# Optimization experiments

Measured on AMD Instinct MI355X. Metric: run time of the kernel, lower is better.

The kernel has to match this reference:

```python
"""Hybrid bidirectional encoder trunk with parallel head groups and DeepNorm post-normalisation.

Per layer l (DEPTH layers):
  u = x @ W_in[l]                           single combined input projection, columns partitioned as
      [q | i | f_fwd | f_bwd | g | fourier]  (HGRN2 group: 8 heads x 128; Fourier group: 4 channel groups x 256)
  HGRN2 group: bidirectional gated linear recurrence with state expansion (chunkwise), per head
      f_t = lb + (1 - lb) * sigmoid(z_t), S_t = diag(f_t) S_{t-1} + (1 - f_t) outer i_t, o_t = S_t^T q_t
      one scan per direction with its own forget gate / lower bound, directions summed,
      then per-head RMSNorm times swish output gate.
  Fourier group: Re(FFT2) over (positions, group channels) per channel group (orthonormal scaling).
  mix = concat(hgrn2_out, fourier_out) @ W_out[l]
  h = LayerNorm(alpha * x + mix);  x = LayerNorm(alpha * h + SwiGLU(h))
Inputs: x (BATCH, SEQ, D_MODEL) float32 plus weights; output (BATCH, SEQ, D_MODEL).
"""
import math
import jax, jax.numpy as jnp
from jax import lax

D_MODEL = 2048
BATCH = 1
SEQ = 8192
DEPTH = 1

MIX_WIDTH = D_MODEL
HGRN_WIDTH = MIX_WIDTH // 2
HGRN_DK = 128
HGRN_HEADS = HGRN_WIDTH // HGRN_DK
HGRN_DV = HGRN_WIDTH // HGRN_HEADS
FOURIER_WIDTH = MIX_WIDTH - HGRN_WIDTH
FOURIER_GROUPS = 4
FOURIER_GDIM = FOURIER_WIDTH // FOURIER_GROUPS
CHUNK = 64
D_FF = int(math.ceil((8 * D_MODEL / 3) / 256) * 256)
PROJ_WIDTH = 5 * HGRN_WIDTH + FOURIER_WIDTH
DEEPNORM_ALPHA = (2.0 * DEPTH) ** 0.25
DEEPNORM_BETA = (8.0 * DEPTH) ** -0.25
LN_EPS = 1e-5
RMS_EPS = 1e-6


def _layernorm(x, g, b):
    xf = x.astype(jnp.float32)
    mu = jnp.mean(xf, axis=-1, keepdims=True)
    var = jnp.mean(jnp.square(xf - mu), axis=-1, keepdims=True)
    y = (xf - mu) * lax.rsqrt(var + LN_EPS) * g.astype(jnp.float32) + b.astype(jnp.float32)
    return y.astype(x.dtype)


def _chunk_recurrence(q, k, v, logf):
    """Chunkwise form of S_t = diag(f_t) S_{t-1} + k_t outer v_t, o_t = S_t^T q_t.
    q, k, logf: (B, T, H, K); v: (B, T, H, V); all float32. Returns (B, T, H, V)."""
    B, T, H, K = q.shape
    V = v.shape[-1]
    N = T // CHUNK
    qc = q.reshape(B, N, CHUNK, H, K)
    kc = k.reshape(B, N, CHUNK, H, K)
    vc = v.reshape(B, N, CHUNK, H, V)
    bcum = jnp.cumsum(logf.reshape(B, N, CHUNK, H, K), axis=2)
    b_last = bcum[:, :, -1:]
    q_dec = qc * jnp.exp(bcum)
    k_inv = kc * jnp.exp(-bcum)
    k_end = kc * jnp.exp(b_last - bcum)
    scores = jnp.einsum('bnthk,bnshk->bnhts', q_dec, k_inv)
    tri = jnp.tril(jnp.ones((CHUNK, CHUNK), dtype=bool))
    scores = jnp.where(tri, scores, 0.0)
    o_intra = jnp.einsum('bnhts,bnshv->bnthv', scores, vc)
    d_state = jnp.einsum('bnshk,bnshv->bnhkv', k_end, vc)
    decay = jnp.exp(b_last[:, :, 0])

    def step(S, inp):
        d, ds = inp
        return d[..., None] * S + ds, S

    S0 = jnp.zeros((B, H, K, V), dtype=q.dtype)
    _, S_prev = lax.scan(step, S0, (jnp.moveaxis(decay, 1, 0), jnp.moveaxis(d_state, 1, 0)))
    S_prev = jnp.moveaxis(S_prev, 0, 1)
    o_inter = jnp.einsum('bnthk,bnhkv->bnthv', q_dec, S_prev)
    return (o_intra + o_inter).reshape(B, T, H, V)


def _forget(z, lb):
    """f = lb + (1 - lb) * sigmoid(z); returns (log f, 1 - f) in float32."""
    f = lb + (1.0 - lb) * jax.nn.sigmoid(z.astype(jnp.float32))
    return jnp.log(f), 1.0 - f


def _hgrn2_group(q_raw, i_raw, zf, zb, g_raw, lb_f, lb_b, g_norm):
    B, T, _ = q_raw.shape
    shp_k = (B, T, HGRN_HEADS, HGRN_DK)
    shp_v = (B, T, HGRN_HEADS, HGRN_DV)
    q = jax.nn.silu(q_raw.astype(jnp.float32)).reshape(shp_k)
    v = i_raw.astype(jnp.float32).reshape(shp_v)
    logf_f, k_f = _forget(zf, lb_f)
    logf_b, k_b = _forget(zb, lb_b)
    o_fwd = _chunk_recurrence(q, k_f.reshape(shp_k), v, logf_f.reshape(shp_k))
    flip = lambda a: jnp.flip(a, axis=1)
    o_bwd = flip(_chunk_recurrence(flip(q), flip(k_b.reshape(shp_k)), flip(v), flip(logf_b.reshape(shp_k))))
    o = o_fwd + o_bwd
    o = o * lax.rsqrt(jnp.mean(jnp.square(o), axis=-1, keepdims=True) + RMS_EPS) * g_norm.astype(jnp.float32)
    o = o * jax.nn.silu(g_raw.astype(jnp.float32)).reshape(shp_v)
    return o.reshape(B, T, HGRN_WIDTH).astype(q_raw.dtype)


def _fourier_group(u):
    B, T, _ = u.shape
    ug = u.astype(jnp.float32).reshape(B, T, FOURIER_GROUPS, FOURIER_GDIM)
    y = jnp.real(jnp.fft.fft2(ug, axes=(1, 3), norm='ortho'))
    return y.reshape(B, T, FOURIER_WIDTH).astype(u.dtype)


def setup_inputs(seed: int = 0) -> dict:
    key = jax.random.key(seed)
    ks = jax.random.split(key, 16)
    f32 = jnp.float32
    x = jax.random.normal(ks[0], (BATCH, SEQ, D_MODEL), f32)
    ln_emb_g = 1.0 + 0.02 * jax.random.normal(ks[1], (D_MODEL,), f32)
    ln_emb_b = 0.02 * jax.random.normal(ks[2], (D_MODEL,), f32)
    w_in = jax.random.normal(ks[3], (DEPTH, D_MODEL, PROJ_WIDTH), f32) * D_MODEL ** -0.5
    lb_fwd_logits = 0.5 * jax.random.normal(ks[4], (DEPTH + 1, HGRN_WIDTH), f32)
    lb_bwd_logits = 0.5 * jax.random.normal(ks[5], (DEPTH + 1, HGRN_WIDTH), f32)
    g_norm = 1.0 + 0.02 * jax.random.normal(ks[6], (DEPTH, HGRN_DV), f32)
    w_out = jax.random.normal(ks[7], (DEPTH, MIX_WIDTH, D_MODEL), f32) * (MIX_WIDTH ** -0.5 * DEEPNORM_BETA)
    ln1_g = 1.0 + 0.02 * jax.random.normal(ks[8], (DEPTH, D_MODEL), f32)
    ln1_b = 0.02 * jax.random.normal(ks[9], (DEPTH, D_MODEL), f32)
    w_gate = jax.random.normal(ks[10], (DEPTH, D_MODEL, D_FF), f32) * D_MODEL ** -0.5
    w_up = jax.random.normal(ks[11], (DEPTH, D_MODEL, D_FF), f32) * D_MODEL ** -0.5
    w_down = jax.random.normal(ks[12], (DEPTH, D_FF, D_MODEL), f32) * (D_FF ** -0.5 * DEEPNORM_BETA)
    ln2_g = 1.0 + 0.02 * jax.random.normal(ks[13], (DEPTH, D_MODEL), f32)
    ln2_b = 0.02 * jax.random.normal(ks[14], (DEPTH, D_MODEL), f32)
    return {"x": x, "ln_emb_g": ln_emb_g, "ln_emb_b": ln_emb_b, "w_in": w_in,
            "lb_fwd_logits": lb_fwd_logits, "lb_bwd_logits": lb_bwd_logits, "g_norm": g_norm,
            "w_out": w_out, "ln1_g": ln1_g, "ln1_b": ln1_b, "w_gate": w_gate, "w_up": w_up,
            "w_down": w_down, "ln2_g": ln2_g, "ln2_b": ln2_b}


def reference(x, ln_emb_g, ln_emb_b, w_in, lb_fwd_logits, lb_bwd_logits, g_norm,
              w_out, ln1_g, ln1_b, w_gate, w_up, w_down, ln2_g, ln2_b):
    lb_fwd_all = jnp.cumsum(jax.nn.softmax(lb_fwd_logits.astype(jnp.float32), axis=0), axis=0)
    lb_bwd_all = jnp.cumsum(jax.nn.softmax(lb_bwd_logits.astype(jnp.float32), axis=0), axis=0)
    h = _layernorm(x, ln_emb_g, ln_emb_b)
    W = HGRN_WIDTH
    for l in range(DEPTH):
        u = h @ w_in[l]
        q_raw = u[..., 0 * W:1 * W]
        i_raw = u[..., 1 * W:2 * W]
        zf = u[..., 2 * W:3 * W]
        zb = u[..., 3 * W:4 * W]
        g_raw = u[..., 4 * W:5 * W]
        u_four = u[..., 5 * W:5 * W + FOURIER_WIDTH]
        o_hgrn = _hgrn2_group(q_raw, i_raw, zf, zb, g_raw, lb_fwd_all[l], lb_bwd_all[l], g_norm[l])
        o_four = _fourier_group(u_four)
        mix = jnp.concatenate([o_hgrn, o_four], axis=-1) @ w_out[l]
        h = _layernorm(DEEPNORM_ALPHA * h + mix, ln1_g[l], ln1_b[l])
        ffn = (jax.nn.silu(h @ w_gate[l]) * (h @ w_up[l])) @ w_down[l]
        h = _layernorm(DEEPNORM_ALPHA * h + ffn, ln2_g[l], ln2_b[l])
    return h
```

## Files before the change

kernel.hip:

```cpp
#include <hip/hip_runtime.h>
#include <hip/hip_cooperative_groups.h>
#include <cstdio>
#include <cstdint>
namespace cg = cooperative_groups;

#ifndef N_LAUNCH_MODE
#define N_LAUNCH_MODE 1
#endif

#define LAS __attribute__((address_space(3)))
typedef _Float16 h16;
typedef _Float16 h16x8 __attribute__((ext_vector_type(8)));
typedef _Float16 h16x4 __attribute__((ext_vector_type(4)));
typedef _Float16 h16x2 __attribute__((ext_vector_type(2)));
typedef short s16x8 __attribute__((ext_vector_type(8)));
typedef float f32x4 __attribute__((ext_vector_type(4)));
typedef float f32x2 __attribute__((ext_vector_type(2)));
typedef unsigned u32x4 __attribute__((ext_vector_type(4)));
typedef unsigned u32x2 __attribute__((ext_vector_type(2)));

constexpr int T = 8192, D = 2048, PW = 6144, FF = 5632, HW = 1024;
constexpr float ALPHA = 1.189207115002721f;
constexpr float LN_EPS = 1e-5f, RMS_EPS = 1e-6f;
constexpr size_t MiB = 1ull << 20;
// ... 55 lines not shown
#pragma unroll
    for (int i = 0; i < 2; ++i) { int R, C; stage_rc(tid * 16 + i * 8192, R, C); const int Rb = Epi::PERM ? ((R & ~31) + perm32(R & 31)) : R;
        voffA[i] = (unsigned)(R * K + C) * 2u; voffB[i] = (unsigned)(Rb * K + C) * 2u; }
    const size_t kstep = (size_t)(BK * 2);
    const size_t hstep = (size_t)HALF * K * 2;
    const size_t tstep = 2 * hstep;
    const unsigned ldsw = (unsigned)wid * 1024u;
    const int aoff = lds_byte(wr * 64 + fr, fq * 8), boff = lds_byte(wc * 32 + fr, fq * 8);
#define PG8_SA(b, h) (((b) * 2 + (h)) * HTB)
#define PG8_SB(b, h) ((4 + (b) * 2 + (h)) * HTB)
#define PG8_STAGE(bufoff, gbase, voff) do { _Pragma("unroll") for (int _i = 0; _i < 2; ++_i) \
        __builtin_amdgcn_global_load_lds((const unsigned*)((const char*)(gbase) + (voff)[_i]), (LAS unsigned*)(lds + (bufoff) + ldsw + _i * 8192), 16, 0, 0); } while (0)
#define PG8_LDA(dst, b, h) do { _Pragma("unroll") for (int m = 0; m < 4; ++m) _Pragma("unroll") for (int k = 0; k < 2; ++k) dst[m][k] = *(const LAS h16x8*)(lds + PG8_SA(b, h) + aoff + m * 2048 + k * 1024); } while (0)
#define PG8_LDB(dst, b, h) do { _Pragma("unroll") for (int n = 0; n < 2; ++n) _Pragma("unroll") for (int k = 0; k < 2; ++k) dst[n][k] = *(const LAS h16x8*)(lds + PG8_SB(b, h) + boff + n * 2048 + k * 1024); } while (0)
#define PG8_MMA(ai, bj, At, Bt) do { __builtin_amdgcn_s_setprio(1); _Pragma("unroll") for (int m = 0; m < 4; ++m) _Pragma("unroll") for (int n = 0; n < 2; ++n) _Pragma("unroll") for (int k = 0; k < 2; ++k) \
        acc[ai][bj][m][n] = __builtin_amdgcn_mfma_f32_16x16x32_f16(Bt[n][k], At[m][k], acc[ai][bj][m][n], 0, 0, 0); __builtin_amdgcn_s_setprio(0); } while (0)
#define PG8_WAIT_V(n) asm volatile("s_waitcnt vmcnt(" #n ")" ::: "memory")
#define PG8_WAIT_L(n) asm volatile("s_waitcnt lgkmcnt(" #n ")" ::: "memory")
#define PG8_BAR __builtin_amdgcn_s_barrier()
#define PG8_SCHED __builtin_amdgcn_sched_barrier(0)
    Unit cur, nxt; int ui = 0;
    if (!S.next(0, cur)) return;
    f32x4 acc[2][2][4][2];
#pragma unroll
    for (int a = 0; a < 2; ++a)
#pragma unroll
        for (int b = 0; b < 2; ++b)
#pragma unroll
            for (int m = 0; m < 4; ++m)
#pragma unroll
                for (int n = 0; n < 2; ++n) acc[a][b][m][n] = (f32x4){0.f, 0.f, 0.f, 0.f};
    h16x8 At[4][2], B0[2][2], B1[2][2];
    const char* cA = (const char*)g.A + (size_t)cur.pm * tstep; const char* cB = (const char*)g.Bt + (size_t)cur.pn * tstep;
    PG8_STAGE(PG8_SB(0, 0), cB, voffB); PG8_STAGE(PG8_SA(0, 0), cA, voffA); PG8_STAGE(PG8_SB(0, 1), cB + hstep, voffB); PG8_STAGE(PG8_SA(0, 1), cA + hstep, voffA);
    if (wr == 1) PG8_BAR;
    PG8_WAIT_V(4); PG8_BAR;
    PG8_STAGE(PG8_SB(1, 0), cB + kstep, voffB); PG8_STAGE(PG8_SA(1, 0), cA + kstep, voffA); PG8_STAGE(PG8_SB(1, 1), cB + hstep + kstep, voffB);
    PG8_WAIT_V(6); PG8_BAR;
    for (;;) {
        const bool has_next = S.next(ui + 1, nxt);
        const char* nA = has_next ? (const char*)g.A + (size_t)nxt.pm * tstep : cA; const char* nB = has_next ? (const char*)g.Bt + (size_t)nxt.pn * tstep : cB;
        for (int t = 0; t < nt; t += 2) {
            const bool last = (t == nt - 2);
            const char* a1 = cA + (size_t)(t + 1) * kstep;
            const char* a2 = last ? nA : cA + (size_t)(t + 2) * kstep; const char* b2 = last ? nB : cB + (size_t)(t + 2) * kstep;
            const char* a3 = a2 + kstep; const char* b3 = b2 + kstep;
            PG8_LDB(B0, 0, 0); PG8_SCHED; PG8_LDA(At, 0, 0); PG8_STAGE(PG8_SA(1, 1), a1 + hstep, voffA);
            PG8_WAIT_L(8); PG8_BAR; PG8_WAIT_L(0); PG8_MMA(0, 0, At, B0); PG8_BAR; PG8_SCHED;
            PG8_LDB(B1, 0, 1); PG8_STAGE(PG8_SB(0, 0), b2, voffB);
            PG8_BAR; PG8_WAIT_L(0); PG8_MMA(0, 1, At, B1); PG8_BAR;
            PG8_LDA(At, 0, 1); PG8_STAGE(PG8_SA(0, 0), a2, voffA);
            PG8_BAR; PG8_WAIT_L(0); PG8_MMA(1, 0, At, B0); PG8_BAR; PG8_SCHED;
            PG8_STAGE(PG8_SB(0, 1), b2 + hstep, voffB);
            PG8_WAIT_V(6); PG8_BAR; PG8_MMA(1, 1, At, B1); PG8_BAR;
            PG8_LDB(B0, 1, 0); PG8_SCHED; PG8_LDA(At, 1, 0); PG8_STAGE(PG8_SA(0, 1), a2 + hstep, voffA);
            PG8_WAIT_L(8); PG8_BAR; PG8_WAIT_L(0); PG8_MMA(0, 0, At, B0); PG8_BAR; PG8_SCHED;
            PG8_LDB(B1, 1, 1); PG8_STAGE(PG8_SB(1, 0), b3, voffB);
            PG8_BAR; PG8_WAIT_L(0); PG8_MMA(0, 1, At, B1); PG8_BAR;
            PG8_LDA(At, 1, 1); PG8_STAGE(PG8_SA(1, 0), a3, voffA);
            PG8_BAR; PG8_WAIT_L(0); PG8_MMA(1, 0, At, B0); PG8_BAR; PG8_SCHED;
            PG8_STAGE(PG8_SB(1, 1), b3 + hstep, voffB);
            PG8_WAIT_V(6); PG8_BAR; PG8_MMA(1, 1, At, B1); PG8_BAR;
        }
        E(acc, cur, wr, wc, fr, fq);
        if (!has_next) break;
#pragma unroll
        for (int a = 0; a < 2; ++a)
#pragma unroll
            for (int b = 0; b < 2; ++b)
#pragma unroll
                for (int m = 0; m < 4; ++m)
#pragma unroll
                    for (int n = 0; n < 2; ++n) acc[a][b][m][n] = (f32x4){0.f, 0.f, 0.f, 0.f};
        cur = nxt; cA = nA; cB = nB; ++ui;
    }
    PG8_WAIT_V(0);
    if (wr == 0) PG8_BAR;
    PG8_BAR;
#undef PG8_SA
#undef PG8_SB
#undef PG8_STAGE
#undef PG8_LDA
#undef PG8_LDB
#undef PG8_MMA
#undef PG8_WAIT_V
#undef PG8_WAIT_L
#undef PG8_BAR
#undef PG8_SCHED
}

struct EpiU {
    static constexpr bool PERM = true;
    h16* ubase;
    __device__ __forceinline__ void operator()(const f32x4 (&acc)[2][2][4][2], const Unit& u, int wr, int wc, int fr, int fq) const {
        const int row0 = u.pm * BM + wr * 64 + fr; int colt = u.pn * BM; const int blk = colt >> 10; colt &= 1023;
        const int dblk = blk == 4 ? 5 : (blk == 5 ? 4 : blk);
        h16* base = ubase + (size_t)dblk * UBLK; const bool act = (blk == 0) || (blk == 4);
        const int col0 = colt + wc * 32 + 8 * fq;
#pragma unroll
        for (int ai = 0; ai < 2; ++ai)
#pragma unroll
            for (int m = 0; m < 4; ++m) { h16* rowp = base + (size_t)(row0 + ai * HALF + m * 16) * 1024 + col0;
#pragma unroll
                for (int bj = 0; bj < 2; ++bj) { f32x4 v0 = acc[ai][bj][m][0], v1 = acc[ai][bj][m][1];
                    if (act) {
#pragma unroll
                        for (int j = 0; j < 4; ++j) { v0[j] = silu_f(v0[j]); v1[j] = silu_f(v1[j]); } }
                    u32x4 w; w.x = pkh(v0[0], v0[1]); w.y = pkh(v0[2], v0[3]); w.z = pkh(v1[0], v1[1]); w.w = pkh(v1[2], v1[3]);
                    *(u32x4*)(rowp + bj * HALF) = w; } }
    }
};
struct EpiRes {
    static constexpr bool PERM = false;
    float* Y; const h16* H;
    __device__ __forceinline__ void operator()(const f32x4 (&acc)[2][2][4][2], const Unit& u, int wr, int wc, int fr, int fq) const {
        const int row0 = u.pm * BM + wr * 64 + fr, col0 = u.pn * BM + wc * 32 + 4 * fq;
#pragma unroll
        for (int ai = 0; ai < 2; ++ai)
#pragma unroll
            for (int m = 0; m < 4; ++m) { const size_t ro = (size_t)(row0 + ai * HALF + m * 16) * D + col0;
#pragma unroll
                for (int bj = 0; bj < 2; ++bj)
#pragma unroll
                    for (int n = 0; n < 2; ++n) { const h16x4 hv = *(const h16x4*)(H + ro + bj * HALF + n * 16);
                        f32x4 y = acc[ai][bj][m][n]; y[0] += ALPHA * (float)hv[0]; y[1] += ALPHA * (float)hv[1]; y[2] += ALPHA * (float)hv[2]; y[3] += ALPHA * (float)hv[3];
                        *(f32x4*)(Y + ro + bj * HALF + n * 16) = y; } }
    }
};
struct EpiGlu {
    static constexpr bool PERM = true;
    h16* O;
    __device__ __forceinline__ void operator()(const f32x4 (&acc)[2][2][4][2], const Unit& u, int wr, int wc, int fr, int fq) const {
        const int row0 = u.pm * BM + wr * 64 + fr, col0 = u.pn * HALF + wc * 32 + 8 * fq;
#pragma unroll
        for (int ai = 0; ai < 2; ++ai)
#pragma unroll
            for (int m = 0; m < 4; ++m) { h16* rowp = O + (size_t)(row0 + ai * HALF + m * 16) * FF + col0;
                const f32x4 g0 = acc[ai][0][m][0], g1 = acc[ai][0][m][1], u0 = acc[ai][1][m][0], u1 = acc[ai][1][m][1];
                float r[8];
#pragma unroll
                for (int j = 0; j < 4; ++j) { r[j] = silu_f(g0[j]) * u0[j]; r[4 + j] = silu_f(g1[j]) * u1[j]; }
                u32x4 w; w.x = pkh(r[0], r[1]); w.y = pkh(r[2], r[3]); w.z = pkh(r[4], r[5]); w.w = pkh(r[6], r[7]);
                *(u32x4*)rowp = w; }
    }
};
}

template <class RM>
__device__ __forceinline__ void transpose_item(const float* W, int K, int N, h16* WT, LAS float* scr, int item, int lane, RM rm) {
    const int nblk = N / 32, kb = item / nblk, nb = item % nblk, k0 = 64 * kb, n0 = 32 * nb;
#pragma unroll 8
    for (int i = 0; i < 32; ++i) { const int kk = 2 * i + (lane >> 5); scr[kk * 33 + (lane & 31)] = W[(size_t)(k0 + kk) * N + n0 + (lane & 31)]; }
    LDS_WAIT();
    const int c = lane & 7;
#pragma unroll
    for (int j = 0; j < 4; ++j) { const int n = (lane >> 3) + 8 * j; const LAS float* s = scr + (8 * c) * 33 + n;
        u32x4 o; o.x = pkh(s[0 * 33], s[1 * 33]); o.y = pkh(s[2 * 33], s[3 * 33]); o.z = pkh(s[4 * 33], s[5 * 33]); o.w = pkh(s[6 * 33], s[7 * 33]);
        *(u32x4*)(WT + (size_t)rm(n0 + n) * K + k0 + 8 * c) = o; }
    LDS_WAIT();
}
struct RmId { __device__ __forceinline__ int operator()(int n) const { return n; } };
struct RmGate { __device__ __forceinline__ int operator()(int n) const { return (n >> 7) * 256 + (n & 127); } };
struct RmUp { __device__ __forceinline__ int operator()(int n) const { return (n >> 7) * 256 + 128 + (n & 127); } };

template <bool F32OUT>
__device__ __forceinline__ void ln_row(const float* xrow, const float* gam, const float* bet, void* orow, int lane) {
    const f32x4* xr = (const f32x4*)xrow + lane;
    f32x4 v[8]; float s = 0.f;
#pragma unroll
    for (int j = 0; j < 8; ++j) { v[j] = xr[64 * j]; s += (v[j][0] + v[j][1]) + (v[j][2] + v[j][3]); }
    const float mean = wave_sum(s) * (1.f / D); float s2 = 0.f;
#pragma unroll
    for (int j = 0; j < 8; ++j) { v[j] = v[j] - mean; s2 += (v[j][0] * v[j][0] + v[j][1] * v[j][1]) + (v[j][2] * v[j][2] + v[j][3] * v[j][3]); }
    const float rstd = __builtin_amdgcn_rsqf(wave_sum(s2) * (1.f / D) + LN_EPS);
#pragma unroll
    for (int j = 0; j < 8; ++j) {
        const f32x4 gg = *((const f32x4*)gam + 64 * j + lane), bb = *((const f32x4*)bet + 64 * j + lane);
        f32x4 y = v[j] * rstd * gg + bb;
        if (F32OUT) *((f32x4*)orow + 64 * j + lane) = y;
        else { u32x2 w; w.x = pkh(y[0], y[1]); w.y = pkh(y[2], y[3]); *((u32x2*)orow + 64 * j + lane) = w; }
    }
}

__device__ __forceinline__ void phase0(const Params& p, LAS unsigned char* lds) {
    const int tid = threadIdx.x, lane = tid & 63, wave = tid >> 6, G = gridDim.x;
    const int gw = blockIdx.x * 8 + wave, NGW = G * 8;
    h16* h0 = (h16*)(p.ws + OFF_H0);
    {
        h16* FcT = (h16*)(p.ws + OFF_TAB); h16* F128 = FcT + 512 * 256; h16* G64 = F128 + 256 * 256;
        const int gt = blockIdx.x * 512 + tid, NT = G * 512;
        for (int i = gt; i < 512 * 256; i += NT) { const int nn = i >> 8, c = i & 255, cp = nn >> 1, ri = nn & 1; const float fr = (float)((c * cp) & 255) * (1.f / 256.f);
            FcT[i] = (h16)((ri ? -__builtin_amdgcn_sinf(fr) : __builtin_amdgcn_cosf(fr)) * 0.0625f); }
        for (int i = gt; i < 256 * 256; i += NT) { const int rho = i >> 8, kap = i & 255, ka = rho >> 1, rp = rho & 1, ri = kap >> 7, th = kap & 127; const float fr = (float)((ka * th) & 127) * (1.f / 128.f);
            const float cs = __builtin_amdgcn_cosf(fr), sn = __builtin_amdgcn_sinf(fr); const float v = rp == 0 ? (ri == 0 ? cs : sn) : (ri == 0 ? -sn : cs);
            F128[i] = (h16)(v * 0.08838834764831845f); }
        for (int i = gt; i < 64 * 128; i += NT) { const int kb = i >> 7, kk = i & 127, ri = kk >> 6, tl = kk & 63; const float fr = (float)((kb * tl) & 63) * (1.f / 64.f);
            G64[i] = (h16)((ri ? __builtin_amdgcn_sinf(fr) : __builtin_amdgcn_cosf(fr)) * 0.125f); }
    }
    for (int r = gw; r < T; r += NGW) ln_row<false>(p.x + (size_t)r * D, p.ln_emb_g, p.ln_emb_b, h0 + (size_t)r * D, lane);
    LAS float* scr = (LAS float*)(lds + wave * 8448);
    constexpr int I_IN = (D / 64) * (PW / 32), I_OUT = (D / 64) * (D / 32);
    for (int it = gw; it < I_IN + I_OUT; it += NGW) {
        if (it < I_IN) transpose_item(p.w_in, D, PW, (h16*)(p.ws + OFF_WIN), scr, it, lane, RmId());
        else transpose_item(p.w_out, D, D, (h16*)(p.ws + OFF_WOUT), scr, it - I_IN, lane, RmId());
    }
}

__device__ __forceinline__ void fa_tile(const Params& p, LAS unsigned char* lds, int tile) {
    const int tid = threadIdx.x, lane = tid & 63, w = __builtin_amdgcn_readfirstlane(tid >> 6), r = lane & 15, g = lane >> 4;
    const int t_lo = tile & 63, grp = tile >> 6;
    const h16* U = (const h16*)(p.ws + OFF_U) + 4 * UBLK;
    const h16* FcT = (const h16*)(p.ws + OFF_TAB); const h16* F128 = FcT + 512 * 256;
    h16* Wtw = (h16*)p.out;
    LAS unsigned char* ldsZ = lds + 67584;
#pragma unroll
    for (int i = 0; i < 8; ++i) { const int idx = tid + 512 * i, row = idx >> 5, ch = idx & 31;
        const u32x4 v = *(const u32x4*)(U + (size_t)(t_lo + 64 * row) * 1024 + grp * 256 + ch * 8);
        *(LAS u32x4*)(lds + row * 528 + ch * 16) = v; }
    h16x8 FA3[2][8];
#pragma unroll
    for (int mi = 0; mi < 2; ++mi)
#pragma unroll
        for (int ks = 0; ks < 8; ++ks) FA3[mi][ks] = *(const h16x8*)(F128 + (16 * (2 * w + mi) + r) * 256 + 32 * ks + 8 * g);
    __syncthreads();
    for (int cb = 0; cb < 4; ++cb) {
        {
            h16x8 Bf[8];
#pragma unroll
            for (int ks = 0; ks < 8; ++ks) Bf[ks] = *(const h16x8*)(FcT + (cb * 128 + 16 * w + r) * 256 + 32 * ks + 8 * g);
            f32x4 acc[8];
#pragma unroll
            for (int mt = 0; mt < 8; ++mt) acc[mt] = (f32x4){0.f, 0.f, 0.f, 0.f};
// ... 11 lines not shown
        {
            f32x4 acc3[2][4];
#pragma unroll
            for (int mi = 0; mi < 2; ++mi)
#pragma unroll
                for (int nt = 0; nt < 4; ++nt) acc3[mi][nt] = (f32x4){0.f, 0.f, 0.f, 0.f};
#pragma unroll
            for (int ks = 0; ks < 8; ++ks)
#pragma unroll
                for (int nt = 0; nt < 4; ++nt) { const h16x8 b = *(const LAS h16x8*)(ldsZ + ((16 * nt + r) * 264 + 32 * ks + 8 * g) * 2);
#pragma unroll
                    for (int mi = 0; mi < 2; ++mi) acc3[mi][nt] = __builtin_amdgcn_mfma_f32_16x16x32_f16(FA3[mi][ks], b, acc3[mi][nt], 0, 0, 0); }
#pragma unroll
            for (int mi = 0; mi < 2; ++mi)
#pragma unroll
                for (int pp = 0; pp < 2; ++pp) { const int k_a = 8 * (2 * w + mi) + 2 * g + pp; const float ang = (float)(t_lo * k_a) * (1.f / 8192.f);
                    const float wr_ = __builtin_amdgcn_cosf(ang), wi_ = -__builtin_amdgcn_sinf(ang);
                    h16* dst = Wtw + ((((size_t)t_lo * 128 + k_a) * 4 + grp) * 256 + cb * 64 + r) * 2;
#pragma unroll
                    for (int nt = 0; nt < 4; ++nt) { const float re = acc3[mi][nt][2 * pp], im = acc3[mi][nt][2 * pp + 1];
                        *(unsigned*)(dst + nt * 32) = pkh(re * wr_ - im * wi_, re * wi_ + im * wr_); } }
        }
        __syncthreads();
    }
}

__device__ __forceinline__ void fb_tile(const Params& p, LAS unsigned char* lds, int tile, const h16x8 (&Bg)[4][4]) {
    const int tid = threadIdx.x, lane = tid & 63, w = __builtin_amdgcn_readfirstlane(tid >> 6), r = lane & 15, g = lane >> 4;
    const int k_a = tile & 127, grp = tile >> 7;
    const h16* Wtw = (const h16*)p.out;
    h16* mix = (h16*)(p.ws + OFF_MIX);
    LAS h16* ldsW = (LAS h16*)lds;
#pragma unroll
    for (int i = 0; i < 8; ++i) { const int idx = tid + 512 * i, t_lo = idx >> 6, ch = idx & 63;
        const h16x8 v = *(const h16x8*)(Wtw + ((((size_t)t_lo * 128 + k_a) * 4 + grp) * 256 + 4 * ch) * 2);
#pragma unroll
        for (int q = 0; q < 4; ++q) { ldsW[(4 * ch + q) * 136 + t_lo] = v[2 * q]; ldsW[(4 * ch + q) * 136 + 64 + t_lo] = v[2 * q + 1]; } }
    __syncthreads();
    f32x4 acc[2][4];
#pragma unroll
    for (int mi = 0; mi < 2; ++mi)
#pragma unroll
        for (int nt = 0; nt < 4; ++nt) acc[mi][nt] = (f32x4){0.f, 0.f, 0.f, 0.f};
#pragma unroll
    for (int ks = 0; ks < 4; ++ks)
#pragma unroll
        for (int mi = 0; mi < 2; ++mi) { const h16x8 a = *(const LAS h16x8*)(ldsW + (16 * (2 * w + mi) + r) * 136 + 32 * ks + 8 * g);
#pragma unroll
            for (int nt = 0; nt < 4; ++nt) acc[mi][nt] = __builtin_amdgcn_mfma_f32_16x16x32_f16(a, Bg[nt][ks], acc[mi][nt], 0, 0, 0); }
#pragma unroll
    for (int mi = 0; mi < 2; ++mi)
#pragma unroll
        for (int nt = 0; nt < 4; ++nt) { const int tp = k_a + 128 * (16 * nt + r); u32x2 o; o.x = pkh(acc[mi][nt][0], acc[mi][nt][1]); o.y = pkh(acc[mi][nt][2], acc[mi][nt][3]);
            *(u32x2*)(mix + (size_t)tp * D + 1024 + grp * 256 + 16 * (2 * w + mi) + 4 * g) = o; }
    __syncthreads();
}

__device__ __forceinline__ void prep_item(const Params& p, LAS unsigned char* lds, int item) {
    const int tid = threadIdx.x, lane = tid & 63, w = __builtin_amdgcn_readfirstlane(tid >> 6), r = lane & 15, g = lane >> 4;
    const int n = item & 127, h = (item >> 7) & 7, d = item >> 10;
    const h16* ub = (const h16*)(p.ws + OFF_U);
    const h16* uq = ub, *uv = ub + UBLK, *uz = ub + (size_t)(2 + d) * UBLK;
    unsigned char* rec = p.ws + OFF_PQ + (size_t)item * REC_BYTES;
    h16* vfr = (h16*)((unsigned char*)p.out + 32 * MiB + (size_t)item * 16384);
    float* dec = (float*)(p.ws + OFF_DEC) + (size_t)item * 128;
    LAS unsigned short* Qb = (LAS unsigned short*)lds;
    LAS unsigned short* KIb = (LAS unsigned short*)(lds + 17408);
// ... 63 lines not shown
            *(u32x2*)(rec + ((size_t)(jt * 2 + (st >> 1)) * 64 + lp) * 16 + 8 * (g & 1)) = o; }
    }
    __syncthreads();
}

struct StepLd { h16x8 ke0, ke1, bv0, bv1, pf; h16x4 q[4]; f32x4 dec; };
__device__ __forceinline__ void scan_load(StepLd& L, const unsigned char* rec0, const unsigned char* vf0, const float* dec0, int n, int w, int lane, int vs) {
    n = n < 127 ? n : 127;
    const unsigned char* rec = rec0 + (size_t)n * REC_BYTES;
    L.pf = *(const h16x8*)(rec + ((size_t)((w & 3) * 2 + (w >> 2)) * 64 + lane) * 16);
#pragma unroll
    for (int jt = 0; jt < 4; ++jt) L.q[jt] = *(const h16x4*)(rec + 8192 + ((size_t)(w * 4 + jt) * 64 + lane) * 8);
    L.ke0 = *(const h16x8*)(rec + 24576 + ((size_t)(w * 2 + 0) * 64 + lane) * 16);
    L.ke1 = *(const h16x8*)(rec + 24576 + ((size_t)(w * 2 + 1) * 64 + lane) * 16);
    const unsigned char* vf = vf0 + (size_t)n * 16384;
    L.bv0 = *(const h16x8*)(vf + ((size_t)(vs * 2 + 0) * 64 + lane) * 16);
    L.bv1 = *(const h16x8*)(vf + ((size_t)(vs * 2 + 1) * 64 + lane) * 16);
    L.dec = *(const f32x4*)(dec0 + (size_t)n * 128 + 16 * w + 4 * (lane >> 4));
}
__device__ __forceinline__ void scan_step(const StepLd& L, f32x4& S, LAS unsigned char* lds, float* od, int n, int d, int w, int lane) {
    const h16x4 sb = __builtin_convertvector(S, h16x4);
    f32x4 o[4];
#pragma unroll
    for (int jt = 0; jt < 4; ++jt) o[jt] = __builtin_amdgcn_mfma_f32_16x16x16f16(L.q[jt], sb, (f32x4){0.f, 0.f, 0.f, 0.f}, 0, 0, 0);
    const h16x8 bvp = (w >> 2) ? L.bv1 : L.bv0;
#pragma unroll
    for (int jt = 0; jt < 4; ++jt) if (jt == (w & 3)) o[jt] = __builtin_amdgcn_mfma_f32_16x16x32_f16(L.pf, bvp, o[jt], 0, 0, 0);
    S = S * L.dec;
    S = __builtin_amdgcn_mfma_f32_16x16x32_f16(L.ke0, L.bv0, S, 0, 0, 0);
    S = __builtin_amdgcn_mfma_f32_16x16x32_f16(L.ke1, L.bv1, S, 0, 0, 0);
    LAS unsigned char* pb = lds + (n & 1) * 32768;
#pragma unroll
    for (int jt = 0; jt < 4; ++jt) *(LAS f32x4*)(pb + ((w * 4 + jt) * 64 + lane) * 16) = o[jt];
    __syncthreads();
    if (w < 4) {
        f32x4 tot = (f32x4){0.f, 0.f, 0.f, 0.f};
#pragma unroll
        for (int ww = 0; ww < 8; ++ww) tot += *(const LAS f32x4*)(pb + ((ww * 4 + w) * 64 + lane) * 16);
        const int r = lane & 15, g = lane >> 4;
#pragma unroll
        for (int i = 0; i < 4; ++i) { const int tau = 64 * n + 16 * w + 4 * g + i, t = d ? (T - 1 - tau) : tau; od[(size_t)t * 1024 + r] = tot[i]; }
    }
}
__device__ __forceinline__ void scan_job(const Params& p, LAS unsigned char* lds, int job) {
    const int tid = threadIdx.x, lane = tid & 63, w = __builtin_amdgcn_readfirstlane(tid >> 6);
    const int vs = job & 7, h = (job >> 3) & 7, d = job >> 6;
    const size_t item0 = (size_t)(d * 8 + h) * 128;
    const unsigned char* rec0 = p.ws + OFF_PQ + item0 * REC_BYTES;
    const unsigned char* vf0 = (const unsigned char*)p.out + 32 * MiB + item0 * 16384;
    const float* dec0 = (const float*)(p.ws + OFF_DEC) + item0 * 128;
    float* od = (float*)(p.ws + OFF_ODIR) + (size_t)d * T * 1024 + h * 128 + vs * 16;
    f32x4 S = (f32x4){0.f, 0.f, 0.f, 0.f};
    StepLd b0, b1, b2, b3;
    scan_load(b0, rec0, vf0, dec0, 0, w, lane, vs); scan_load(b1, rec0, vf0, dec0, 1, w, lane, vs); scan_load(b2, rec0, vf0, dec0, 2, w, lane, vs);
    for (int n = 0; n < 128; n += 4) {
        scan_load(b3, rec0, vf0, dec0, n + 3, w, lane, vs); scan_step(b0, S, lds, od, n, d, w, lane);
        scan_load(b0, rec0, vf0, dec0, n + 4, w, lane, vs); scan_step(b1, S, lds, od, n + 1, d, w, lane);
        scan_load(b1, rec0, vf0, dec0, n + 5, w, lane, vs); scan_step(b2, S, lds, od, n + 2, d, w, lane);
        scan_load(b2, rec0, vf0, dec0, n + 6, w, lane, vs); scan_step(b3, S, lds, od, n + 3, d, w, lane);
    }
    __syncthreads();
}

__device__ __forceinline__ void phase4(const Params& p, LAS unsigned char* lds) {
    const int tid = threadIdx.x, lane = tid & 63, wave = tid >> 6, G = gridDim.x;
    const int gw = blockIdx.x * 8 + wave, NGW = G * 8;
    const float* of = (const float*)(p.ws + OFF_ODIR); const float* ob = of + (size_t)T * 1024;
    const h16* ug = (const h16*)(p.ws + OFF_U) + 5 * UBLK;
    h16* mix = (h16*)(p.ws + OFF_MIX);
    const f32x2 gn = *((const f32x2*)p.g_norm + lane);
    for (int it = gw; it < T * 8; it += NGW) { const int t = it >> 3, h = it & 7; const size_t o = (size_t)t * 1024 + h * 128 + 2 * lane;
        const f32x2 a = *(const f32x2*)(of + o), b = *(const f32x2*)(ob + o); const float o0 = a.x + b.x, o1 = a.y + b.y;
        const float ss = wave_sum(o0 * o0 + o1 * o1); const float rs = __builtin_amdgcn_rsqf(ss * (1.f / 128.f) + RMS_EPS);
        const h16x2 gv = *(const h16x2*)(ug + o);
        *(unsigned*)(mix + (size_t)t * D + h * 128 + 2 * lane) = pkh(o0 * rs * gn.x * (float)gv.x, o1 * rs * gn.y * (float)gv.y); }
    LAS float* scr = (LAS float*)(lds + wave * 8448);
    constexpr int I_G = (D / 64) * (FF / 32), I_D = (FF / 64) * (D / 32);
    for (int it = gw; it < 2 * I_G + I_D; it += NGW) {
        if (it < I_G) transpose_item(p.w_gate, D, FF, (h16*)(p.ws + OFF_WGU), scr, it, lane, RmGate());
        else if (it < 2 * I_G) transpose_item(p.w_up, D, FF, (h16*)(p.ws + OFF_WGU), scr, it - I_G, lane, RmUp());
        else transpose_item(p.w_down, FF, D, (h16*)(p.ws + OFF_WD), scr, it - 2 * I_G, lane, RmId());
    }
}

__global__ void __launch_bounds__(512, 2) fwd_megakernel(Params p) {
    extern __shared__ __attribute__((aligned(16))) unsigned char shm[];
    LAS unsigned char* lds = (LAS unsigned char*)shm;
    const int G = gridDim.x, bid = blockIdx.x, tid = threadIdx.x, lane = tid & 63, wave = tid >> 6;
    const int gw = bid * 8 + wave, NGW = G * 8;
#define RUN(ph) (p.ph_lo <= (ph) && (ph) < p.ph_hi)
#define SYNC(ph) do { if (p.ph_lo < (ph) && (ph) < p.ph_hi) cg::this_grid().sync(); } while (0)
    if (RUN(0)) phase0(p, lds);
    SYNC(1);
    if (RUN(1)) { pg8::Gemm g{(const h16*)(p.ws + OFF_H0), (const h16*)(p.ws + OFF_WIN), T, PW, D}; pg8::StaticOrder S; S.init(T, PW, G, bid);
        pg8::EpiU E{(h16*)(p.ws + OFF_U)}; pg8::gemm_phase(lds, g, S, E); }
    SYNC(2);
    if (RUN(2)) {
        for (int tile = bid; tile < 256; tile += G) fa_tile(p, lds, tile);
        for (int item = bid; item < 2048; item += G) prep_item(p, lds, item);
    }
    SYNC(3);
    if (RUN(3)) {
        for (int job = bid; job < 128; job += G) scan_job(p, lds, job);
        const int fb0 = G > 128 ? 128 : 0, nfb = G - fb0;
        if (bid >= fb0) {
            const int r = lane & 15, g = lane >> 4;
            const h16* G64 = (const h16*)(p.ws + OFF_TAB) + 512 * 256 + 256 * 256;
            h16x8 Bg[4][4];
#pragma unroll
            for (int nt = 0; nt < 4; ++nt)
#pragma unroll
                for (int ks = 0; ks < 4; ++ks) Bg[nt][ks] = *(const h16x8*)(G64 + (16 * nt + r) * 128 + 32 * ks + 8 * g);
            for (int tile = bid - fb0; tile < 512; tile += nfb) fb_tile(p, lds, tile, Bg);
        }
    }
    SYNC(4);
    if (RUN(4)) phase4(p, lds);
    SYNC(5);
    if (RUN(5)) { pg8::Gemm g{(const h16*)(p.ws + OFF_MIX), (const h16*)(p.ws + OFF_WOUT), T, D, D}; pg8::StaticOrder S; S.init(T, D, G, bid);
        pg8::EpiRes E{p.out, (const h16*)(p.ws + OFF_H0)}; pg8::gemm_phase(lds, g, S, E); }
    SYNC(6);
    if (RUN(6)) { h16* h1 = (h16*)(p.ws + OFF_H0);
        for (int r = gw; r < T; r += NGW) ln_row<false>(p.out + (size_t)r * D, p.ln1_g, p.ln1_b, h1 + (size_t)r * D, lane); }
    SYNC(7);
    if (RUN(7)) { pg8::Gemm g{(const h16*)(p.ws + OFF_H0), (const h16*)(p.ws + OFF_WGU), T, 2 * FF, D}; pg8::StaticOrder S; S.init(T, 2 * FF, G, bid);
        pg8::EpiGlu E{(h16*)(p.ws + OFF_ACT)}; pg8::gemm_phase(lds, g, S, E); }
    SYNC(8);
    if (RUN(8)) { pg8::Gemm g{(const h16*)(p.ws + OFF_ACT), (const h16*)(p.ws + OFF_WD), T, D, FF}; pg8::StaticOrder S; S.init(T, D, G, bid);
        pg8::EpiRes E{p.out, (const h16*)(p.ws + OFF_H0)}; pg8::gemm_phase(lds, g, S, E); }
    SYNC(9);
    if (RUN(9)) { for (int r = gw; r < T; r += NGW) ln_row<true>(p.out + (size_t)r * D, p.ln2_g, p.ln2_b, p.out + (size_t)r * D, lane); }
}

extern "C" void kernel_launch(void* const* d_in, const int* in_sizes, int n_in, void* d_out, int out_size, void* d_ws, size_t ws_size, hipStream_t stream) {
    static int grid = 0;
    if (grid == 0) {
        if (n_in != 15 || in_sizes[0] != T * D || out_size != T * D || ws_size < WS_NEED) { fprintf(stderr, "kernel_launch: unexpected shapes (n_in %d in0 %d out %d ws %zu)\n", n_in, n_in > 0 ? in_sizes[0] : -1, out_size, ws_size); grid = -1; return; }
        int dev = 0, cus = 0, per_cu = 0;
        hipGetDevice(&dev); hipDeviceGetAttribute(&cus, hipDeviceAttributeMultiprocessorCount, dev);
        if (hipFuncSetAttribute((const void*)fwd_megakernel, hipFuncAttributeMaxDynamicSharedMemorySize, LDS_BYTES) != hipSuccess) { fprintf(stderr, "kernel_launch: hipFuncSetAttribute failed\n"); grid = -1; return; }
        if (hipOccupancyMaxActiveBlocksPerMultiprocessor(&per_cu, (const void*)fwd_megakernel, 512, LDS_BYTES) != hipSuccess || per_cu < 1) { fprintf(stderr, "kernel_launch: occupancy query gave %d\n", per_cu); per_cu = 1; }
        (void)hipGetLastError();
        grid = cus * 1;
        if (grid > 256) grid = 256;
    }
    if (grid < 0) return;
    Params p{};
    p.x = (const float*)d_in[0]; p.ln_emb_g = (const float*)d_in[1]; p.ln_emb_b = (const float*)d_in[2]; p.w_in = (const float*)d_in[3];
    p.lbf = (const float*)d_in[4]; p.lbb = (const float*)d_in[5]; p.g_norm = (const float*)d_in[6]; p.w_out = (const float*)d_in[7];
    p.ln1_g = (const float*)d_in[8]; p.ln1_b = (const float*)d_in[9]; p.w_gate = (const float*)d_in[10]; p.w_up = (const float*)d_in[11];
    p.w_down = (const float*)d_in[12]; p.ln2_g = (const float*)d_in[13]; p.ln2_b = (const float*)d_in[14];
    p.out = (float*)d_out; p.ws = (unsigned char*)d_ws;
#if N_LAUNCH_MODE == 1
    p.ph_lo = 0; p.ph_hi = 10;
    void* args[] = {&p};
    hipError_t e = hipLaunchCooperativeKernel((const void*)fwd_megakernel, dim3(grid), dim3(512), args, LDS_BYTES, stream);
    if (e != hipSuccess) fprintf(stderr, "cooperative launch failed: %s (grid %d)\n", hipGetErrorString(e), grid);
#else
    for (int ph = 0; ph < 10; ++ph) { p.ph_lo = ph; p.ph_hi = ph + 1; hipLaunchKernelGGL(fwd_megakernel, dim3(grid), dim3(512), LDS_BYTES, stream, p); }
#endif
}
```

Measured before the change: 1.343 ms.

## Rework GEMM main-loop barrier schedule and batch loads across epilogue, LN, transpose, scan

The GEMM inner loop is restructured so that both B fragments load together and two MFMA groups run per barrier pair. This halves the number of barrier round-trips, and the wave-group staggering barrier moves around the epilogue. Several other phases get batched loads: the residual epilogue prefetches all H values before computing, the transpose uses 16-byte vector loads, LayerNorm affine parameters are hoisted out of the row loop, and the RMSNorm gate loop processes all 8 heads per row. The scan job ordering, the Fourier LDS fill index mapping and one __syncthreads are also changed, and a PROBE_MASK repeat-launch hook is added for non-cooperative mode. The changed wait counts and barrier placement risk LDS hazards and higher register pressure.

```diff
diff --git a/kernel.hip b/kernel.hip
--- a/kernel.hip
+++ b/kernel.hip
@@ -111,9 +111,9 @@
                 for (int n = 0; n < 2; ++n) acc[a][b][m][n] = (f32x4){0.f, 0.f, 0.f, 0.f};
     h16x8 At[4][2], B0[2][2], B1[2][2];
     const char* cA = (const char*)g.A + (size_t)cur.pm * tstep; const char* cB = (const char*)g.Bt + (size_t)cur.pn * tstep;
-    PG8_STAGE(PG8_SB(0, 0), cB, voffB); PG8_STAGE(PG8_SA(0, 0), cA, voffA); PG8_STAGE(PG8_SB(0, 1), cB + hstep, voffB); PG8_STAGE(PG8_SA(0, 1), cA + hstep, voffA);
+    PG8_STAGE(PG8_SB(0, 0), cB, voffB); PG8_STAGE(PG8_SB(0, 1), cB + hstep, voffB); PG8_STAGE(PG8_SA(0, 0), cA, voffA); PG8_STAGE(PG8_SA(0, 1), cA + hstep, voffA);
     if (wr == 1) PG8_BAR;
-    PG8_WAIT_V(4); PG8_BAR;
+    PG8_WAIT_V(2); PG8_BAR;
     PG8_STAGE(PG8_SB(1, 0), cB + kstep, voffB); PG8_STAGE(PG8_SA(1, 0), cA + kstep, voffA); PG8_STAGE(PG8_SB(1, 1), cB + hstep + kstep, voffB);
     PG8_WAIT_V(6); PG8_BAR;
     for (;;) {
@@ -124,23 +124,16 @@
             const char* a1 = cA + (size_t)(t + 1) * kstep;
             const char* a2 = last ? nA : cA + (size_t)(t + 2) * kstep; const char* b2 = last ? nB : cB + (size_t)(t + 2) * kstep;
             const char* a3 = a2 + kstep; const char* b3 = b2 + kstep;
-            PG8_LDB(B0, 0, 0); PG8_SCHED; PG8_LDA(At, 0, 0); PG8_STAGE(PG8_SA(1, 1), a1 + hstep, voffA);
-            PG8_WAIT_L(8); PG8_BAR; PG8_WAIT_L(0); PG8_MMA(0, 0, At, B0); PG8_BAR; PG8_SCHED;
-            PG8_LDB(B1, 0, 1); PG8_STAGE(PG8_SB(0, 0), b2, voffB);
-            PG8_BAR; PG8_WAIT_L(0); PG8_MMA(0, 1, At, B1); PG8_BAR;
-            PG8_LDA(At, 0, 1); PG8_STAGE(PG8_SA(0, 0), a2, voffA);
-            PG8_BAR; PG8_WAIT_L(0); PG8_MMA(1, 0, At, B0); PG8_BAR; PG8_SCHED;
-            PG8_STAGE(PG8_SB(0, 1), b2 + hstep, voffB);
-            PG8_WAIT_V(6); PG8_BAR; PG8_MMA(1, 1, At, B1); PG8_BAR;
-            PG8_LDB(B0, 1, 0); PG8_SCHED; PG8_LDA(At, 1, 0); PG8_STAGE(PG8_SA(0, 1), a2 + hstep, voffA);
-            PG8_WAIT_L(8); PG8_BAR; PG8_WAIT_L(0); PG8_MMA(0, 0, At, B0); PG8_BAR; PG8_SCHED;
-            PG8_LDB(B1, 1, 1); PG8_STAGE(PG8_SB(1, 0), b3, voffB);
-            PG8_BAR; PG8_WAIT_L(0); PG8_MMA(0, 1, At, B1); PG8_BAR;
-            PG8_LDA(At, 1, 1); PG8_STAGE(PG8_SA(1, 0), a3, voffA);
-            PG8_BAR; PG8_WAIT_L(0); PG8_MMA(1, 0, At, B0); PG8_BAR; PG8_SCHED;
-            PG8_STAGE(PG8_SB(1, 1), b3 + hstep, voffB);
-            PG8_WAIT_V(6); PG8_BAR; PG8_MMA(1, 1, At, B1); PG8_BAR;
+            PG8_LDB(B0, 0, 0); PG8_LDB(B1, 0, 1); PG8_SCHED; PG8_LDA(At, 0, 0); PG8_STAGE(PG8_SA(1, 1), a1 + hstep, voffA);
+            PG8_WAIT_V(8); PG8_WAIT_L(0); PG8_BAR; PG8_MMA(0, 0, At, B0); PG8_MMA(0, 1, At, B1); PG8_BAR; PG8_SCHED;
+            PG8_LDA(At, 0, 1); PG8_STAGE(PG8_SB(0, 0), b2, voffB); PG8_STAGE(PG8_SB(0, 1), b2 + hstep, voffB); PG8_STAGE(PG8_SA(0, 0), a2, voffA);
+            PG8_WAIT_V(8); PG8_WAIT_L(0); PG8_BAR; PG8_MMA(1, 0, At, B0); PG8_MMA(1, 1, At, B1); PG8_BAR; PG8_SCHED;
+            PG8_LDB(B0, 1, 0); PG8_LDB(B1, 1, 1); PG8_SCHED; PG8_LDA(At, 1, 0); PG8_STAGE(PG8_SA(0, 1), a2 + hstep, voffA);
+            PG8_WAIT_V(8); PG8_WAIT_L(0); PG8_BAR; PG8_MMA(0, 0, At, B0); PG8_MMA(0, 1, At, B1); PG8_BAR; PG8_SCHED;
+            PG8_LDA(At, 1, 1); PG8_STAGE(PG8_SB(1, 0), b3, voffB); PG8_STAGE(PG8_SB(1, 1), b3 + hstep, voffB); PG8_STAGE(PG8_SA(1, 0), a3, voffA);
+            PG8_WAIT_V(8); PG8_WAIT_L(0); PG8_BAR; PG8_MMA(1, 0, At, B0); PG8_MMA(1, 1, At, B1); PG8_BAR; PG8_SCHED;
         }
+        if (wr == 0) PG8_BAR;
         E(acc, cur, wr, wc, fr, fq);
         if (!has_next) break;
 #pragma unroll
@@ -152,9 +145,9 @@
 #pragma unroll
                     for (int n = 0; n < 2; ++n) acc[a][b][m][n] = (f32x4){0.f, 0.f, 0.f, 0.f};
         cur = nxt; cA = nA; cB = nB; ++ui;
+        if (wr == 1) PG8_BAR;
     }
     PG8_WAIT_V(0);
-    if (wr == 0) PG8_BAR;
     PG8_BAR;
 #undef PG8_SA
 #undef PG8_SB
@@ -195,15 +188,23 @@
     __device__ __forceinline__ void operator()(const f32x4 (&acc)[2][2][4][2], const Unit& u, int wr, int wc, int fr, int fq) const {
         const int row0 = u.pm * BM + wr * 64 + fr, col0 = u.pn * BM + wc * 32 + 4 * fq;
 #pragma unroll
-        for (int ai = 0; ai < 2; ++ai)
-#pragma unroll
-            for (int m = 0; m < 4; ++m) { const size_t ro = (size_t)(row0 + ai * HALF + m * 16) * D + col0;
+        for (int ai = 0; ai < 2; ++ai) {
+            h16x4 hv[4][2][2];
+#pragma unroll
+            for (int m = 0; m < 4; ++m)
 #pragma unroll
                 for (int bj = 0; bj < 2; ++bj)
 #pragma unroll
-                    for (int n = 0; n < 2; ++n) { const h16x4 hv = *(const h16x4*)(H + ro + bj * HALF + n * 16);
-                        f32x4 y = acc[ai][bj][m][n]; y[0] += ALPHA * (float)hv[0]; y[1] += ALPHA * (float)hv[1]; y[2] += ALPHA * (float)hv[2]; y[3] += ALPHA * (float)hv[3];
-                        *(f32x4*)(Y + ro + bj * HALF + n * 16) = y; } }
+                    for (int n = 0; n < 2; ++n) hv[m][bj][n] = *(const h16x4*)(H + (size_t)(row0 + ai * HALF + m * 16) * D + col0 + bj * HALF + n * 16);
+#pragma unroll
+            for (int m = 0; m < 4; ++m)
+#pragma unroll
+                for (int bj = 0; bj < 2; ++bj)
+#pragma unroll
+                    for (int n = 0; n < 2; ++n) { f32x4 y = acc[ai][bj][m][n]; const h16x4 h4 = hv[m][bj][n];
+                        y[0] += ALPHA * (float)h4[0]; y[1] += ALPHA * (float)h4[1]; y[2] += ALPHA * (float)h4[2]; y[3] += ALPHA * (float)h4[3];
+                        *(f32x4*)(Y + (size_t)(row0 + ai * HALF + m * 16) * D + col0 + bj * HALF + n * 16) = y; }
+        }
     }
 };
 struct EpiGlu {
@@ -228,8 +229,11 @@
 template <class RM>
 __device__ __forceinline__ void transpose_item(const float* W, int K, int N, h16* WT, LAS float* scr, int item, int lane, RM rm) {
     const int nblk = N / 32, kb = item / nblk, nb = item % nblk, k0 = 64 * kb, n0 = 32 * nb;
-#pragma unroll 8
-    for (int i = 0; i < 32; ++i) { const int kk = 2 * i + (lane >> 5); scr[kk * 33 + (lane & 31)] = W[(size_t)(k0 + kk) * N + n0 + (lane & 31)]; }
+    f32x4 v[8];
+#pragma unroll
+    for (int i = 0; i < 8; ++i) v[i] = *(const f32x4*)(W + (size_t)(k0 + (lane >> 3) + 8 * i) * N + n0 + 4 * (lane & 7));
+#pragma unroll
+    for (int i = 0; i < 8; ++i) { LAS float* d = scr + ((lane >> 3) + 8 * i) * 33 + 4 * (lane & 7); d[0] = v[i][0]; d[1] = v[i][1]; d[2] = v[i][2]; d[3] = v[i][3]; }
     LDS_WAIT();
     const int c = lane & 7;
 #pragma unroll
@@ -242,8 +246,13 @@
 struct RmGate { __device__ __forceinline__ int operator()(int n) const { return (n >> 7) * 256 + (n & 127); } };
 struct RmUp { __device__ __forceinline__ int operator()(int n) const { return (n >> 7) * 256 + 128 + (n & 127); } };
 
+struct LnAff { f32x4 g[8], b[8]; };
+__device__ __forceinline__ void ln_load_aff(LnAff& A, const float* gam, const float* bet, int lane) {
+#pragma unroll
+    for (int j = 0; j < 8; ++j) { A.g[j] = *((const f32x4*)gam + 64 * j + lane); A.b[j] = *((const f32x4*)bet + 64 * j + lane); }
+}
 template <bool F32OUT>
-__device__ __forceinline__ void ln_row(const float* xrow, const float* gam, const float* bet, void* orow, int lane) {
+__device__ __forceinline__ void ln_row(const float* xrow, const LnAff& A, void* orow, int lane) {
     const f32x4* xr = (const f32x4*)xrow + lane;
     f32x4 v[8]; float s = 0.f;
 #pragma unroll
@@ -254,8 +263,7 @@
     const float rstd = __builtin_amdgcn_rsqf(wave_sum(s2) * (1.f / D) + LN_EPS);
 #pragma unroll
     for (int j = 0; j < 8; ++j) {
-        const f32x4 gg = *((const f32x4*)gam + 64 * j + lane), bb = *((const f32x4*)bet + 64 * j + lane);
-        f32x4 y = v[j] * rstd * gg + bb;
+        f32x4 y = v[j] * rstd * A.g[j] + A.b[j];
         if (F32OUT) *((f32x4*)orow + 64 * j + lane) = y;
         else { u32x2 w; w.x = pkh(y[0], y[1]); w.y = pkh(y[2], y[3]); *((u32x2*)orow + 64 * j + lane) = w; }
     }
@@ -276,7 +284,8 @@
         for (int i = gt; i < 64 * 128; i += NT) { const int kb = i >> 7, kk = i & 127, ri = kk >> 6, tl = kk & 63; const float fr = (float)((kb * tl) & 63) * (1.f / 64.f);
             G64[i] = (h16)((ri ? __builtin_amdgcn_sinf(fr) : __builtin_amdgcn_cosf(fr)) * 0.125f); }
     }
-    for (int r = gw; r < T; r += NGW) ln_row<false>(p.x + (size_t)r * D, p.ln_emb_g, p.ln_emb_b, h0 + (size_t)r * D, lane);
+    { LnAff A; ln_load_aff(A, p.ln_emb_g, p.ln_emb_b, lane);
+      for (int r = gw; r < T; r += NGW) ln_row<false>(p.x + (size_t)r * D, A, h0 + (size_t)r * D, lane); }
     LAS float* scr = (LAS float*)(lds + wave * 8448);
     constexpr int I_IN = (D / 64) * (PW / 32), I_OUT = (D / 64) * (D / 32);
     for (int it = gw; it < I_IN + I_OUT; it += NGW) {
@@ -354,7 +363,7 @@
     h16* mix = (h16*)(p.ws + OFF_MIX);
     LAS h16* ldsW = (LAS h16*)lds;
 #pragma unroll
-    for (int i = 0; i < 8; ++i) { const int idx = tid + 512 * i, t_lo = idx >> 6, ch = idx & 63;
+    for (int i = 0; i < 8; ++i) { const int mm = w * 8 + i, t_lo = 16 * (mm & 3) + (tid & 15), ch = 4 * (mm >> 2) + ((tid >> 4) & 3);
         const h16x8 v = *(const h16x8*)(Wtw + ((((size_t)t_lo * 128 + k_a) * 4 + grp) * 256 + 4 * ch) * 2);
 #pragma unroll
         for (int q = 0; q < 4; ++q) { ldsW[(4 * ch + q) * 136 + t_lo] = v[2 * q]; ldsW[(4 * ch + q) * 136 + 64 + t_lo] = v[2 * q + 1]; } }
@@ -484,7 +493,7 @@
     LAS unsigned char* pb = lds + (n & 1) * 32768;
 #pragma unroll
     for (int jt = 0; jt < 4; ++jt) *(LAS f32x4*)(pb + ((w * 4 + jt) * 64 + lane) * 16) = o[jt];
-    __syncthreads();
+    asm volatile("s_waitcnt lgkmcnt(0)" ::: "memory"); __builtin_amdgcn_s_barrier(); asm volatile("" ::: "memory");
     if (w < 4) {
         f32x4 tot = (f32x4){0.f, 0.f, 0.f, 0.f};
 #pragma unroll
@@ -496,7 +505,7 @@
 }
 __device__ __forceinline__ void scan_job(const Params& p, LAS unsigned char* lds, int job) {
     const int tid = threadIdx.x, lane = tid & 63, w = __builtin_amdgcn_readfirstlane(tid >> 6);
-    const int vs = job & 7, h = (job >> 3) & 7, d = job >> 6;
+    const int hd = (job & 7) * 2 + (job >> 6), vs = (job >> 3) & 7, h = hd & 7, d = hd >> 3;
     const size_t item0 = (size_t)(d * 8 + h) * 128;
     const unsigned char* rec0 = p.ws + OFF_PQ + item0 * REC_BYTES;
     const unsigned char* vf0 = (const unsigned char*)p.out + 32 * MiB + item0 * 16384;
@@ -521,11 +530,15 @@
     const h16* ug = (const h16*)(p.ws + OFF_U) + 5 * UBLK;
     h16* mix = (h16*)(p.ws + OFF_MIX);
     const f32x2 gn = *((const f32x2*)p.g_norm + lane);
-    for (int it = gw; it < T * 8; it += NGW) { const int t = it >> 3, h = it & 7; const size_t o = (size_t)t * 1024 + h * 128 + 2 * lane;
-        const f32x2 a = *(const f32x2*)(of + o), b = *(const f32x2*)(ob + o); const float o0 = a.x + b.x, o1 = a.y + b.y;
-        const float ss = wave_sum(o0 * o0 + o1 * o1); const float rs = __builtin_amdgcn_rsqf(ss * (1.f / 128.f) + RMS_EPS);
-        const h16x2 gv = *(const h16x2*)(ug + o);
-        *(unsigned*)(mix + (size_t)t * D + h * 128 + 2 * lane) = pkh(o0 * rs * gn.x * (float)gv.x, o1 * rs * gn.y * (float)gv.y); }
+    for (int t = gw; t < T; t += NGW) {
+        f32x2 a[8], b[8]; h16x2 gv[8];
+#pragma unroll
+        for (int h = 0; h < 8; ++h) { const size_t o = (size_t)t * 1024 + h * 128 + 2 * lane; a[h] = *(const f32x2*)(of + o); b[h] = *(const f32x2*)(ob + o); gv[h] = *(const h16x2*)(ug + o); }
+#pragma unroll
+        for (int h = 0; h < 8; ++h) { const float o0 = a[h].x + b[h].x, o1 = a[h].y + b[h].y;
+            const float ss = wave_sum(o0 * o0 + o1 * o1); const float rs = __builtin_amdgcn_rsqf(ss * (1.f / 128.f) + RMS_EPS);
+            *(unsigned*)(mix + (size_t)t * D + h * 128 + 2 * lane) = pkh(o0 * rs * gn.x * (float)gv[h].x, o1 * rs * gn.y * (float)gv[h].y); }
+    }
     LAS float* scr = (LAS float*)(lds + wave * 8448);
     constexpr int I_G = (D / 64) * (FF / 32), I_D = (FF / 64) * (D / 32);
     for (int it = gw; it < 2 * I_G + I_D; it += NGW) {
@@ -540,19 +553,22 @@
     LAS unsigned char* lds = (LAS unsigned char*)shm;
     const int G = gridDim.x, bid = blockIdx.x, tid = threadIdx.x, lane = tid & 63, wave = tid >> 6;
     const int gw = bid * 8 + wave, NGW = G * 8;
-#define RUN(ph) (p.ph_lo <= (ph) && (ph) < p.ph_hi)
+#ifndef PROBE_MASK
+#define PROBE_MASK 0
+#endif
+#define RUN(ph) if (p.ph_lo <= (ph) && (ph) < p.ph_hi)
 #define SYNC(ph) do { if (p.ph_lo < (ph) && (ph) < p.ph_hi) cg::this_grid().sync(); } while (0)
-    if (RUN(0)) phase0(p, lds);
+    RUN(0) phase0(p, lds);
     SYNC(1);
-    if (RUN(1)) { pg8::Gemm g{(const h16*)(p.ws + OFF_H0), (const h16*)(p.ws + OFF_WIN), T, PW, D}; pg8::StaticOrder S; S.init(T, PW, G, bid);
+    RUN(1) { pg8::Gemm g{(const h16*)(p.ws + OFF_H0), (const h16*)(p.ws + OFF_WIN), T, PW, D}; pg8::StaticOrder S; S.init(T, PW, G, bid);
         pg8::EpiU E{(h16*)(p.ws + OFF_U)}; pg8::gemm_phase(lds, g, S, E); }
     SYNC(2);
-    if (RUN(2)) {
+    RUN(2) {
         for (int tile = bid; tile < 256; tile += G) fa_tile(p, lds, tile);
         for (int item = bid; item < 2048; item += G) prep_item(p, lds, item);
     }
     SYNC(3);
-    if (RUN(3)) {
+    RUN(3) {
         for (int job = bid; job < 128; job += G) scan_job(p, lds, job);
         const int fb0 = G > 128 ? 128 : 0, nfb = G - fb0;
         if (bid >= fb0) {
@@ -567,21 +583,23 @@
         }
     }
     SYNC(4);
-    if (RUN(4)) phase4(p, lds);
+    RUN(4) phase4(p, lds);
     SYNC(5);
-    if (RUN(5)) { pg8::Gemm g{(const h16*)(p.ws + OFF_MIX), (const h16*)(p.ws + OFF_WOUT), T, D, D}; pg8::StaticOrder S; S.init(T, D, G, bid);
+    RUN(5) { pg8::Gemm g{(const h16*)(p.ws + OFF_MIX), (const h16*)(p.ws + OFF_WOUT), T, D, D}; pg8::StaticOrder S; S.init(T, D, G, bid);
         pg8::EpiRes E{p.out, (const h16*)(p.ws + OFF_H0)}; pg8::gemm_phase(lds, g, S, E); }
     SYNC(6);
-    if (RUN(6)) { h16* h1 = (h16*)(p.ws + OFF_H0);
-        for (int r = gw; r < T; r += NGW) ln_row<false>(p.out + (size_t)r * D, p.ln1_g, p.ln1_b, h1 + (size_t)r * D, lane); }
+    RUN(6) { h16* h1 = (h16*)(p.ws + OFF_H0);
+        LnAff A; ln_load_aff(A, p.ln1_g, p.ln1_b, lane);
+        for (int r = gw; r < T; r += NGW) ln_row<false>(p.out + (size_t)r * D, A, h1 + (size_t)r * D, lane); }
     SYNC(7);
-    if (RUN(7)) { pg8::Gemm g{(const h16*)(p.ws + OFF_H0), (const h16*)(p.ws + OFF_WGU), T, 2 * FF, D}; pg8::StaticOrder S; S.init(T, 2 * FF, G, bid);
+    RUN(7) { pg8::Gemm g{(const h16*)(p.ws + OFF_H0), (const h16*)(p.ws + OFF_WGU), T, 2 * FF, D}; pg8::StaticOrder S; S.init(T, 2 * FF, G, bid);
         pg8::EpiGlu E{(h16*)(p.ws + OFF_ACT)}; pg8::gemm_phase(lds, g, S, E); }
     SYNC(8);
-    if (RUN(8)) { pg8::Gemm g{(const h16*)(p.ws + OFF_ACT), (const h16*)(p.ws + OFF_WD), T, D, FF}; pg8::StaticOrder S; S.init(T, D, G, bid);
+    RUN(8) { pg8::Gemm g{(const h16*)(p.ws + OFF_ACT), (const h16*)(p.ws + OFF_WD), T, D, FF}; pg8::StaticOrder S; S.init(T, D, G, bid);
         pg8::EpiRes E{p.out, (const h16*)(p.ws + OFF_H0)}; pg8::gemm_phase(lds, g, S, E); }
     SYNC(9);
-    if (RUN(9)) { for (int r = gw; r < T; r += NGW) ln_row<true>(p.out + (size_t)r * D, p.ln2_g, p.ln2_b, p.out + (size_t)r * D, lane); }
+    RUN(9) { LnAff A; ln_load_aff(A, p.ln2_g, p.ln2_b, lane);
+        for (int r = gw; r < T; r += NGW) ln_row<true>(p.out + (size_t)r * D, A, p.out + (size_t)r * D, lane); }
 }
 
 extern "C" void kernel_launch(void* const* d_in, const int* in_sizes, int n_in, void* d_out, int out_size, void* d_ws, size_t ws_size, hipStream_t stream) {
@@ -609,6 +627,6 @@
     hipError_t e = hipLaunchCooperativeKernel((const void*)fwd_megakernel, dim3(grid), dim3(512), args, LDS_BYTES, stream);
     if (e != hipSuccess) fprintf(stderr, "cooperative launch failed: %s (grid %d)\n", hipGetErrorString(e), grid);
 #else
-    for (int ph = 0; ph < 10; ++ph) { p.ph_lo = ph; p.ph_hi = ph + 1; hipLaunchKernelGGL(fwd_megakernel, dim3(grid), dim3(512), LDS_BYTES, stream, p); }
+    for (int ph = 0; ph < 10; ++ph) for (int rp = 0; rp < 1 + ((PROBE_MASK >> ph) & 1); ++rp) { p.ph_lo = ph; p.ph_hi = ph + 1; hipLaunchKernelGGL(fwd_megakernel, dim3(grid), dim3(512), LDS_BYTES, stream, p); }
 #endif
 }
```

Measured after the change: 1.285 ms. 4.3% less time.
